# Kernel tuning notes

Hardware: AMD Instinct MI355X
Metric: run time of the kernel (lower is better)

## Reference

```python
"""Hybrid streaming-encoder residual block (1 layer), Hymba-style parallel head groups.

x: (BATCH, SEQ, D_MODEL) float32 -> y: (BATCH, SEQ, D_MODEL) float32.

Layer:
  h  = RMSNorm(x)
  P  = h @ w_in  -> columns partitioned [q | k | v | u | g] (each MIX_GROUP_W wide)
  group A: stick-breaking attention (8 heads x 64, QK-norm, no softmax, no positions), strictly causal
  group B: chunked spatial-gating MLP (8 channel groups x 64): gelu, u * (W_s norm(g) + b), 128-frame chunks,
           W_s masked to be block lower-triangular on 64-frame streaming chunks
  mix = concat(RMSNorm_A(oA), RMSNorm_B(oB)) @ w_out ; x = x + mix
  x = x + SwiGLU(RMSNorm(x))
"""
import math
import jax, jax.numpy as jnp
from jax import lax

D_MODEL = 1024
BATCH = 8
SEQ = 8192
DEPTH = 1

CHUNK = 64
QBLOCK = 128
SPATIAL_CHUNK = 128
MIX_WIDTH = D_MODEL
MIX_GROUP_W = MIX_WIDTH // 2
SB_HEADS = 8
SB_HEAD_DIM = MIX_GROUP_W // SB_HEADS
SGU_GROUPS = 8
SGU_GROUP_DIM = MIX_GROUP_W // SGU_GROUPS
IN_PROJ_W = 5 * MIX_GROUP_W
D_FF = int(math.ceil((8 * D_MODEL / 3) / 256) * 256)
EPS = 1e-6


def rms_norm(x, g):
    xf = x.astype(jnp.float32)
    y = xf * lax.rsqrt(jnp.mean(xf * xf, axis=-1, keepdims=True) + EPS)
    return (y * g.astype(jnp.float32)).astype(x.dtype)


def stick_breaking_attention(q, k, v):
    """q, k, v: (B, S, H, Dh). A[t,s] = sigmoid(z_ts) * prod_{s<j<t} (1 - sigmoid(z_tj)), s < t."""
    S = q.shape[1]
    dh = q.shape[-1]
    scale = dh ** -0.5
    n_blocks = S // QBLOCK
    outs = []
    for i in range(n_blocks):
        kv_len = (i + 1) * QBLOCK
        q_blk = q[:, i * QBLOCK:(i + 1) * QBLOCK]
        k_pre = k[:, :kv_len]
        v_pre = v[:, :kv_len]
        z = jnp.einsum('bqhd,bkhd->bhqk', q_blk, k_pre).astype(jnp.float32) * scale
        t_pos = i * QBLOCK + jnp.arange(QBLOCK)
        s_pos = jnp.arange(kv_len)
        strict = s_pos[None, :] < t_pos[:, None]
        log_fail = jnp.where(strict, jax.nn.log_sigmoid(-z), 0.0)
        after = lax.cumsum(log_fail, axis=3, reverse=True) - log_fail
        log_a = jax.nn.log_sigmoid(z) + after
        a = jnp.where(strict, jnp.exp(log_a), 0.0)
        outs.append(jnp.einsum('bhqk,bkhd->bqhd', a.astype(v.dtype), v_pre))
    return jnp.concatenate(outs, axis=1)


def chunk_causal_spatial_mask():
    pos = jnp.arange(SPATIAL_CHUNK)
    return (pos[None, :] // CHUNK) <= (pos[:, None] // CHUNK)


def spatial_gating(u, g, w_spatial, b_spatial):
    """u, g: (B, S, G, Dg); w_spatial: (G, L, L); b_spatial: (G, L)."""
    B, S, G, Dg = g.shape
    n = S // SPATIAL_CHUNK
    g_c = g.reshape(B, n, SPATIAL_CHUNK, G, Dg)
    w = jnp.where(chunk_causal_spatial_mask()[None], w_spatial, 0.0).astype(g.dtype)
    s = jnp.einsum('gij,bnjgd->bnigd', w, g_c) + b_spatial.T[None, None, :, :, None].astype(g.dtype)
    return u * s.reshape(B, S, G, Dg)


def setup_inputs(seed: int = 0) -> dict:
    key = jax.random.key(seed)
    ks = jax.random.split(key, 16)
    f32 = jnp.float32

    def nrm(k, shape, scale):
        return jax.random.normal(k, shape, f32) * scale

    return {
        "x": nrm(ks[0], (BATCH, SEQ, D_MODEL), 1.0),
        "attn_norm_g": 1.0 + nrm(ks[1], (D_MODEL,), 0.02),
        "w_in": nrm(ks[2], (D_MODEL, IN_PROJ_W), D_MODEL ** -0.5),
        "q_norm_g": 1.0 + nrm(ks[3], (SB_HEAD_DIM,), 0.02),
        "k_norm_g": 1.0 + nrm(ks[4], (SB_HEAD_DIM,), 0.02),
        "sgu_norm_g": 1.0 + nrm(ks[5], (MIX_GROUP_W,), 0.02),
        "w_spatial": nrm(ks[6], (SGU_GROUPS, SPATIAL_CHUNK, SPATIAL_CHUNK), SPATIAL_CHUNK ** -0.5),
        "b_spatial": nrm(ks[7], (SGU_GROUPS, SPATIAL_CHUNK), 0.02),
        "sb_out_norm_g": 1.0 + nrm(ks[8], (MIX_GROUP_W,), 0.02),
        "sgu_out_norm_g": 1.0 + nrm(ks[9], (MIX_GROUP_W,), 0.02),
        "w_out": nrm(ks[10], (MIX_WIDTH, D_MODEL), MIX_WIDTH ** -0.5),
        "ffn_norm_g": 1.0 + nrm(ks[11], (D_MODEL,), 0.02),
        "w_gate": nrm(ks[12], (D_MODEL, D_FF), D_MODEL ** -0.5),
        "w_up": nrm(ks[13], (D_MODEL, D_FF), D_MODEL ** -0.5),
        "w_down": nrm(ks[14], (D_FF, D_MODEL), D_FF ** -0.5),
    }


def reference(x, attn_norm_g, w_in, q_norm_g, k_norm_g, sgu_norm_g, w_spatial, b_spatial,
              sb_out_norm_g, sgu_out_norm_g, w_out, ffn_norm_g, w_gate, w_up, w_down):
    B, S, _ = x.shape
    for _layer in range(DEPTH):
        h = rms_norm(x, attn_norm_g)
        proj = jnp.einsum('bsd,de->bse', h, w_in)
        q, k, v, u, g = jnp.split(proj, 5, axis=-1)

        q = rms_norm(q.reshape(B, S, SB_HEADS, SB_HEAD_DIM), q_norm_g)
        k = rms_norm(k.reshape(B, S, SB_HEADS, SB_HEAD_DIM), k_norm_g)
        v = v.reshape(B, S, SB_HEADS, SB_HEAD_DIM)
        o_sb = stick_breaking_attention(q, k, v).reshape(B, S, MIX_GROUP_W)

        u = jax.nn.gelu(u)
        g = rms_norm(jax.nn.gelu(g), sgu_norm_g)
        o_sgu = spatial_gating(u.reshape(B, S, SGU_GROUPS, SGU_GROUP_DIM),
                               g.reshape(B, S, SGU_GROUPS, SGU_GROUP_DIM),
                               w_spatial, b_spatial).reshape(B, S, MIX_GROUP_W)

        mixed = jnp.concatenate([rms_norm(o_sb, sb_out_norm_g), rms_norm(o_sgu, sgu_out_norm_g)], axis=-1)
        x = x + jnp.einsum('bse,ed->bsd', mixed, w_out)

        h2 = rms_norm(x, ffn_norm_g)
        ff = jax.nn.silu(jnp.einsum('bsd,df->bsf', h2, w_gate)) * jnp.einsum('bsd,df->bsf', h2, w_up)
        x = x + jnp.einsum('bsf,fd->bsd', ff, w_down)
    return x
```

## Files before the change

### kernel.hip

```cpp
#include <hip/hip_runtime.h>
#include <hip/hip_cooperative_groups.h>
#include <cstdio>
#include <cstdint>
namespace cg = cooperative_groups;
#define MK_N_LAUNCHES 1
namespace pg8 {
#define PG8_LAS __attribute__((address_space(3)))
typedef unsigned short bf16_t;
typedef short bf16x8 __attribute__((ext_vector_type(8)));
typedef float f32x4 __attribute__((ext_vector_type(4)));
typedef unsigned u32x4 __attribute__((ext_vector_type(4)));
constexpr int BM = 256, BK = 64, HALF = 128, HTB = HALF * BK * 2  , STAGE_BYTES = 8 * HTB, NXCD = 8, WGM = 8;

__host__ __device__ __forceinline__ int lds_byte(int r, int c) { const int st = (r >> 4) * 2 + (c >> 5), rr = r & 15, cc = c & 31, ob = rr * 64 + cc * 2; return st * 1024 + (ob ^ (((ob >> 9) & 1) << 5)); }
__host__ __device__ __forceinline__ void stage_rc(int b, int& R, int& C) { const int st = b / 1024, sb = b % 1024, swz = sb ^ (((sb >> 9) & 1) << 5); R = (st >> 1) * 16 + swz / 64; C = (st & 1) * 32 + (swz % 64) / 2; }
__host__ __device__ __forceinline__ int perm32(int rho) { const int n = rho >> 4, i = rho & 15; return 8 * (i >> 2) + 4 * n + (i & 3); }

struct Unit { int pm, pn; };
struct Gemm { const bf16_t* A; const bf16_t* Bt; int M, N, K; };

struct StaticOrder {
    int nM, nN, nwg, G, c;
    __host__ __device__ void init(int M, int N, int G_, int c_) { nM = M / BM; nN = N / BM; nwg = nM * nN; G = G_; c = c_; }
    __host__ __device__ bool next(int i, Unit& u) const {
        const long L = (long)i * G + c; if (L >= nwg) return false;
        int wgid = (int)L; { const int q = nwg / NXCD, r = nwg % NXCD, xcd = wgid % NXCD, off = wgid / NXCD; wgid = (xcd < r ? xcd * (q + 1) : r * (q + 1) + (xcd - r) * q) + off; }
        const int nig = WGM * nN, gid = wgid / nig, fm = gid * WGM, gsz = (nM - fm) < WGM ? (nM - fm) : WGM;
        u.pm = fm + ((wgid % nig) % gsz); u.pn = (wgid % nig) / gsz; return true;
    }
    __device__ __forceinline__ void a_ready(const Unit&) const {}
    __device__ __forceinline__ void done(const Unit&) const {}
};

__device__ __forceinline__ unsigned cvt_pk_bf16(float lo, float hi) { unsigned r; asm volatile("v_cvt_pk_bf16_f32 %0, %1, %2" : "=v"(r) : "v"(lo), "v"(hi)); return r; }
typedef float f32x2 __attribute__((ext_vector_type(2)));
constexpr int MTOK = 65536;
constexpr int VPITCH = MTOK + 2112;
constexpr float NORM_EPS = 1e-6f;
constexpr float QSCALE = 0.125f * 1.4426950408889634f;
__device__ __forceinline__ f32x4 exp2_4(const f32x4 t) { return (f32x4){__builtin_amdgcn_exp2f(t[0]), __builtin_amdgcn_exp2f(t[1]), __builtin_amdgcn_exp2f(t[2]), __builtin_amdgcn_exp2f(t[3])}; }
__device__ __forceinline__ f32x4 rcp_4(const f32x4 t) { return (f32x4){__builtin_amdgcn_rcpf(t[0]), __builtin_amdgcn_rcpf(t[1]), __builtin_amdgcn_rcpf(t[2]), __builtin_amdgcn_rcpf(t[3])}; }
__device__ __forceinline__ f32x4 gelu_tanh4(const f32x4 x) {
    const f32x4 x2 = x * x, p = x2 * (-0.10294324f) + (-2.3022082f), t = x * p;
    return x * rcp_4(exp2_4(t) + 1.0f);
}
typedef unsigned u32x2 __attribute__((ext_vector_type(2)));
__device__ __forceinline__ u32x4 pack8(const f32x4 a, const f32x4 b) { u32x4 w; w.x = cvt_pk_bf16(a[0], a[1]); w.y = cvt_pk_bf16(a[2], a[3]); w.z = cvt_pk_bf16(b[0], b[1]); w.w = cvt_pk_bf16(b[2], b[3]); return w; }
__device__ __forceinline__ float sumsq4(const f32x4 a) { return (a[0] * a[0] + a[1] * a[1]) + (a[2] * a[2] + a[3] * a[3]); }

struct OwnRows {
    int pm, nN;
    __device__ __forceinline__ bool next(int i, Unit& u) const { if (i >= nN) return false; int p = pm; asm volatile("" : "+s"(p));
        u.pm = p; u.pn = i; return true; }
    __device__ __forceinline__ void a_ready(const Unit&) const {}
    __device__ __forceinline__ void done(const Unit&) const {}
};

struct EpiTok1 {
    static constexpr bool PERM = true, AFTER_DRAIN = false;
    bf16_t* Q; size_t kind_stride; const float* rstd1; const float* qg; const float* kg;
    __device__ __forceinline__ void operator()(const f32x4 (&acc)[2][2][4][2], const Unit& u, int wr, int wc, int fr, int fq) const {
        const int kind = u.pn >> 1;
        bf16_t* base = Q + (size_t)kind * kind_stride;
        const int colb = (u.pn & 1) * 256 + wc * 64 + 8 * fq;
        const int row0 = u.pm * BM + wr * 64 + fr;
        f32x4 gv[2][2];
        if (kind < 2) { const float* gp = kind == 0 ? qg : kg; const float sc = kind == 0 ? QSCALE : 1.0f;
#pragma unroll
            for (int bj = 0; bj < 2; ++bj)
#pragma unroll
                for (int n = 0; n < 2; ++n) gv[bj][n] = *(const f32x4*)(gp + 32 * bj + 8 * fq + 4 * n) * sc;
        }
        float r1v[2][4];
#pragma unroll
        for (int ai = 0; ai < 2; ++ai)
#pragma unroll
            for (int m = 0; m < 4; ++m) r1v[ai][m] = rstd1[row0 + ai * HALF + m * 16];
#pragma unroll
        for (int ai = 0; ai < 2; ++ai)
#pragma unroll
            for (int m = 0; m < 4; ++m) {
                const int row = row0 + ai * HALF + m * 16;
                const float r1 = r1v[ai][m];
                f32x4 v[2][2];
#pragma unroll
                for (int bj = 0; bj < 2; ++bj)
#pragma unroll
                    for (int n = 0; n < 2; ++n) v[bj][n] = acc[ai][bj][m][n] * r1;
                if (kind < 2) {
                    float ss = (sumsq4(v[0][0]) + sumsq4(v[0][1])) + (sumsq4(v[1][0]) + sumsq4(v[1][1]));
                    ss += __shfl_xor(ss, 16); ss += __shfl_xor(ss, 32);
                    const float rn = __builtin_amdgcn_rsqf(ss * (1.0f / 64.0f) + NORM_EPS);
#pragma unroll
                    for (int bj = 0; bj < 2; ++bj)
#pragma unroll
                        for (int n = 0; n < 2; ++n) v[bj][n] = v[bj][n] * rn * gv[bj][n];
                } else {
#pragma unroll
                    for (int bj = 0; bj < 2; ++bj)
#pragma unroll
                        for (int n = 0; n < 2; ++n) v[bj][n] = gelu_tanh4(v[bj][n]);
                }
                const int hg = (u.pn & 1) * 4 + wc;
                if (kind < 2) {
                    bf16_t* kp = base + ((size_t)((row >> 5) * 8 + hg) * 4 * 64 + (row & 31) * 2 + (fq & 1)) * 8;
#pragma unroll
                    for (int bj = 0; bj < 2; ++bj) *(u32x4*)(kp + (size_t)(2 * bj + (fq >> 1)) * 512) = pack8(v[bj][0], v[bj][1]);
                } else {
#pragma unroll
                    for (int bj = 0; bj < 2; ++bj) { bf16_t* up = base + ((((size_t)((row >> 5) * 8 + hg) * 4 + 2 * bj + (fq >> 1)) * 64 + (row & 31) * 2) * 2 + (fq & 1)) * 4;
                        u32x2 w0, w1; w0.x = cvt_pk_bf16(v[bj][0][0], v[bj][0][1]); w0.y = cvt_pk_bf16(v[bj][0][2], v[bj][0][3]); w1.x = cvt_pk_bf16(v[bj][1][0], v[bj][1][1]); w1.y = cvt_pk_bf16(v[bj][1][2], v[bj][1][3]);
                        *(u32x2*)up = w0; *(u32x2*)(up + 8) = w1; }
                }
            }
    }
};

struct EpiCh1 {
    static constexpr bool PERM = true, AFTER_DRAIN = false;
    bf16_t* Vt; bf16_t* Gt; const float* rstd1; float* gss;
    __device__ __forceinline__ void operator()(const f32x4 (&acc)[2][2][4][2], const Unit& u, int wr, int wc, int fr, int fq) const {
        const int tok0 = u.pn * BM + wc * 32 + 8 * fq;
        f32x4 rs[2][2];
#pragma unroll
        for (int bj = 0; bj < 2; ++bj)
#pragma unroll
            for (int n = 0; n < 2; ++n) rs[bj][n] = *(const f32x4*)(rstd1 + tok0 + bj * HALF + 4 * n);
        const bool isg = u.pm >= 2;
        const int ch0 = (u.pm & 1) * 256 + wr * 64 + fr;
        f32x4 sq[2][2];
#pragma unroll
        for (int bj = 0; bj < 2; ++bj)
#pragma unroll
            for (int n = 0; n < 2; ++n) sq[bj][n] = (f32x4){0.f, 0.f, 0.f, 0.f};
#pragma unroll
        for (int ai = 0; ai < 2; ++ai)
#pragma unroll
            for (int m = 0; m < 4; ++m) {
#pragma unroll
// ... 186 lines not shown
#pragma unroll
                        for (int m_ = 0; m_ < 4; ++m_) { const float rr = mp_[a_ * HALF + m_ * 16];
#pragma unroll
                            for (int b_ = 0; b_ < 2; ++b_)
#pragma unroll
                                for (int n_ = 0; n_ < 2; ++n_) acc[a_][b_][m_][n_] = acc[a_][b_][m_][n_] * rr; } } }
            const char* a1 = cA + (size_t)(t + 1) * kstep;
            const char* a2 = last ? nA : cA + (size_t)(t + 2) * kstep; const char* b2 = last ? nB : cB + (size_t)(t + 2) * kstep;
            const char* a3 = a2 + kstep; const char* b3 = b2 + kstep;
            if (last && has_next) S.a_ready(nxt);
            if constexpr (SP2) {
            PG8_LDB(B0, 0, 0); PG8_LDB(B1, 0, 1); PG8_SCHED; PG8_LDA(At, 0, 0); PG8_STAGE(PG8_SA(1, 1), a1 + hstep, voffA);
            PG8_WAIT_V(8); PG8_WAIT_L(0); PG8_BAR; PG8_MMA(0, 0, At, B0); PG8_MMA(0, 1, At, B1); PG8_BAR; PG8_SCHED;
            PG8_LDA(At, 0, 1); PG8_STAGE(PG8_SB(0, 0), b2, voffB); PG8_STAGE(PG8_SB(0, 1), b2 + hstep, voffB); PG8_STAGE(PG8_SA(0, 0), a2, voffA);
            PG8_WAIT_V(8); PG8_WAIT_L(0); PG8_BAR; PG8_MMA(1, 0, At, B0); PG8_MMA(1, 1, At, B1); PG8_BAR; PG8_SCHED;
            PG8_LDB(B0, 1, 0); PG8_LDB(B1, 1, 1); PG8_SCHED; PG8_LDA(At, 1, 0); PG8_STAGE(PG8_SA(0, 1), a2 + hstep, voffA);
            PG8_WAIT_V(8); PG8_WAIT_L(0); PG8_BAR; PG8_MMA(0, 0, At, B0); PG8_MMA(0, 1, At, B1); PG8_BAR; PG8_SCHED;
            PG8_LDA(At, 1, 1); PG8_STAGE(PG8_SB(1, 0), b3, voffB); PG8_STAGE(PG8_SB(1, 1), b3 + hstep, voffB); PG8_STAGE(PG8_SA(1, 0), a3, voffA);
            PG8_WAIT_V(8); PG8_WAIT_L(0); PG8_BAR; PG8_MMA(1, 0, At, B0); PG8_MMA(1, 1, At, B1); PG8_BAR; PG8_SCHED;
            } else {
            PG8_LDB(B0, 0, 0); PG8_SCHED; PG8_LDA(At, 0, 0); PG8_STAGE(PG8_SA(1, 1), a1 + hstep, voffA);
            PG8_WAIT_L(8); PG8_BAR; PG8_WAIT_L(0); PG8_MMA(0, 0, At, B0); PG8_BAR; PG8_SCHED;
            PG8_LDB(B1, 0, 1); PG8_STAGE(PG8_SB(0, 0), b2, voffB);
            PG8_BAR; PG8_WAIT_L(0); PG8_MMA(0, 1, At, B1); PG8_BAR;
            PG8_LDA(At, 0, 1); PG8_STAGE(PG8_SA(0, 0), a2, voffA);
            PG8_BAR; PG8_WAIT_L(0); PG8_MMA(1, 0, At, B0); PG8_BAR; PG8_SCHED;
            PG8_STAGE(PG8_SB(0, 1), b2 + hstep, voffB);
            PG8_WAIT_V(6); PG8_BAR; PG8_MMA(1, 1, At, B1); PG8_BAR;
            PG8_LDB(B0, 1, 0); PG8_SCHED; PG8_LDA(At, 1, 0); PG8_STAGE(PG8_SA(0, 1), a2 + hstep, voffA);
            PG8_WAIT_L(8); PG8_BAR; PG8_WAIT_L(0); PG8_MMA(0, 0, At, B0); PG8_BAR; PG8_SCHED;
            PG8_LDB(B1, 1, 1); PG8_STAGE(PG8_SB(1, 0), b3, voffB);
            PG8_BAR; PG8_WAIT_L(0); PG8_MMA(0, 1, At, B1); PG8_BAR;
            PG8_LDA(At, 1, 1); PG8_STAGE(PG8_SA(1, 0), a3, voffA);
            PG8_BAR; PG8_WAIT_L(0); PG8_MMA(1, 0, At, B0); PG8_BAR; PG8_SCHED;
            PG8_STAGE(PG8_SB(1, 1), b3 + hstep, voffB);
            PG8_WAIT_V(6); PG8_BAR; PG8_MMA(1, 1, At, B1); PG8_BAR;
            }
        }
        if constexpr (ALIGN_EPI) { if (wr == 0) PG8_BAR; }
        if constexpr (!Epi::AFTER_DRAIN) { E(acc, cur, wr, wc, fr, fq); S.done(cur); }
        if (!has_next) break;
#pragma unroll
        for (int a = 0; a < 2; ++a)
#pragma unroll
            for (int b = 0; b < 2; ++b)
#pragma unroll
                for (int m = 0; m < 4; ++m)
#pragma unroll
                    for (int n = 0; n < 2; ++n) acc[a][b][m][n] = (f32x4){0.f, 0.f, 0.f, 0.f};
        cur = nxt; cA = nA; cB = nB; ++ui;
        if constexpr (ALIGN_EPI) { if (wr == 1) PG8_BAR; }
    }
    PG8_WAIT_V(0);
    if constexpr (!ALIGN_EPI) { if (wr == 0) PG8_BAR; }
    PG8_BAR;
    if constexpr (Epi::AFTER_DRAIN) { E.fused(acc, cur, wr, wc, fr, fq, lds, wid, lane); S.done(cur); }
#undef PG8_SA
#undef PG8_SB
#undef PG8_STAGE
#undef PG8_LDA
#undef PG8_LDB
#undef PG8_MMA
#undef PG8_WAIT_V
#undef PG8_WAIT_L
#undef PG8_BAR
#undef PG8_SCHED
}
}

namespace mixp {
using pg8::bf16_t; using pg8::bf16x8; using pg8::f32x4; using pg8::u32x4; using pg8::MTOK; using pg8::VPITCH; using pg8::NORM_EPS;
typedef float f32x16 __attribute__((ext_vector_type(16)));
typedef short s16x4 __attribute__((ext_vector_type(4)));
typedef unsigned u32x2 __attribute__((ext_vector_type(2)));
typedef float f32x2_t __attribute__((ext_vector_type(2))); typedef __bf16 bf16x2_t __attribute__((ext_vector_type(2)));
#define MX_LAS __attribute__((address_space(3)))
#define MFMA32(a, b, c) __builtin_amdgcn_mfma_f32_32x32x16_bf16((a), (b), (c), 0, 0, 0)
__device__ __forceinline__ unsigned cvtpk(float lo, float hi) { f32x2_t v = {lo, hi}; bf16x2_t b = __builtin_convertvector(v, bf16x2_t); return __builtin_bit_cast(unsigned, b); }
__device__ __forceinline__ float bf2f(short s) { return __uint_as_float(((unsigned)(unsigned short)s) << 16); }
__device__ __forceinline__ float half_sum(float v) { auto rr = __builtin_amdgcn_permlane32_swap(__float_as_uint(v), __float_as_uint(v), false, false); return __uint_as_float(rr[0]) + __uint_as_float(rr[1]); }

struct MixArgs { const bf16_t *Q, *K, *U, *Vt, *Gt, *Wsb; const float *gss, *bsp, *sgn, *gA, *gB; bf16_t* mixed; float* rowsc; };

__device__ __forceinline__ void mix_phase(MX_LAS unsigned char* lds, const MixArgs& a, int u_begin, int u_end) {
    const int tid = threadIdx.x, lane = tid & 63, l32 = lane & 31, hi = lane >> 5;
    const int w = __builtin_amdgcn_readfirstlane(tid >> 6);
    MX_LAS bf16x8* gnl = (MX_LAS bf16x8*)(lds + w * 16384) + lane;
    MX_LAS float* rgs = (MX_LAS float*)(lds + 131072 + 512);
    MX_LAS float* rtab = (MX_LAS float*)(lds + 131072 + 1024);
    MX_LAS float* part = (MX_LAS float*)(lds + 131072 + 2048);
    MX_LAS float* gtab = (MX_LAS float*)(lds + 131072 + 10240);
    const f32x16 zero16 = {0.f, 0.f, 0.f, 0.f, 0.f, 0.f, 0.f, 0.f, 0.f, 0.f, 0.f, 0.f, 0.f, 0.f, 0.f, 0.f};
    const float ninf = -__builtin_inff();
    { gtab[tid] = a.gA[tid]; gtab[512 + tid] = a.gB[tid]; }
    const MX_LAS float* gl = gtab + 64 * w + 4 * hi;
    for (int unit = u_begin; unit < u_end; ++unit) {
        const int tok0 = unit * 128;
        const int s0 = (unit & 63) * 128;
        const size_t seq0 = (size_t)(unit >> 6) * 8192;
        if (tid < 128) { const int t = tok0 + tid; const float s = (a.gss[t] + a.gss[MTOK + t]) + (a.gss[2 * MTOK + t] + a.gss[3 * MTOK + t]); rgs[tid] = __builtin_amdgcn_rsqf(s * (1.0f / 512.0f) + NORM_EPS); }
        __syncthreads();
#pragma unroll
        for (int cb = 0; cb < 2; ++cb) { const int c = 64 * w + 32 * cb + l32; const float sg = a.sgn[c]; const bf16_t* gp = a.Gt + (((size_t)unit * 8 + w) * 2 + cb) * 8 * 512 + (l32 * 2 + hi) * 8;
            bf16x8 raw[8];
#pragma unroll
            for (int kk = 0; kk < 8; ++kk) raw[kk] = *(const bf16x8*)(gp + kk * 512);
#pragma unroll
            for (int kk = 0; kk < 8; ++kk) {
                const f32x4 r0 = *(const MX_LAS f32x4*)(rgs + 16 * kk + 8 * hi) * sg, r1 = *(const MX_LAS f32x4*)(rgs + 16 * kk + 8 * hi + 4) * sg;
                u32x4 pk; pk.x = cvtpk(bf2f(raw[kk][0]) * r0[0], bf2f(raw[kk][1]) * r0[1]); pk.y = cvtpk(bf2f(raw[kk][2]) * r0[2], bf2f(raw[kk][3]) * r0[3]);
                pk.z = cvtpk(bf2f(raw[kk][4]) * r1[0], bf2f(raw[kk][5]) * r1[1]); pk.w = cvtpk(bf2f(raw[kk][6]) * r1[2], bf2f(raw[kk][7]) * r1[3]);
                gnl[(cb * 8 + kk) * 64] = __builtin_bit_cast(bf16x8, pk); } }
#define MX_STORE2(X, GP, COFF) do { _Pragma("unroll") for (int k = 0; k < 4; k += 2) { \
                const f32x4 g0 = *(const MX_LAS f32x4*)((GP) + 8 * k), g1 = *(const MX_LAS f32x4*)((GP) + 8 * k + 8); \
                unsigned ax = cvtpk(X[4 * k] * g0[0], X[4 * k + 1] * g0[1]), ay = cvtpk(X[4 * k + 2] * g0[2], X[4 * k + 3] * g0[3]); \
                unsigned bx_ = cvtpk(X[4 * k + 4] * g1[0], X[4 * k + 5] * g1[1]), by_ = cvtpk(X[4 * k + 6] * g1[2], X[4 * k + 7] * g1[3]); \
                auto rx = __builtin_amdgcn_permlane32_swap(ax, bx_, false, false); auto ry = __builtin_amdgcn_permlane32_swap(ay, by_, false, false); \
                u32x4 v; v.x = rx[0]; v.y = ry[0]; v.z = rx[1]; v.w = ry[1]; \
                *(u32x4*)(mp + (COFF) + 8 * k) = v; } } while (0)
        {
            bf16x8 wX[8], wY[8]; s16x4 uX0[4], uX1[4], uY0[4], uY1[4]; float bX, bY;
#define MX_SG_LOAD(ib_, W_, U0_, U1_, B_) do { \
                const bf16_t* wp = a.Wsb + (size_t)(w * 4 + (ib_)) * 8 * 512 + (l32 * 2 + hi) * 8; _Pragma("unroll") for (int kk = 0; kk < 8; ++kk) W_[kk] = *(const bf16x8*)(wp + kk * 512); \
                const bf16_t* up = a.U + ((size_t)((tok0 >> 5) + (ib_)) * 8 + w) * 4 * 512 + (l32 * 2 + hi) * 8; \
                _Pragma("unroll") for (int q = 0; q < 2; ++q) { const bf16x8 ua = *(const bf16x8*)(up + q * 512), ub = *(const bf16x8*)(up + (2 + q) * 512); \
                    U0_[2 * q] = __builtin_shufflevector(ua, ua, 0, 1, 2, 3); U0_[2 * q + 1] = __builtin_shufflevector(ua, ua, 4, 5, 6, 7); U1_[2 * q] = __builtin_shufflevector(ub, ub, 0, 1, 2, 3); U1_[2 * q + 1] = __builtin_shufflevector(ub, ub, 4, 5, 6, 7); } \
                B_ = a.bsp[w * 128 + 32 * (ib_) + l32]; } while (0)
#define MX_SG_RUN(ib_, W_, U0_, U1_, B_) do { f32x16 sg0 = zero16, sg1 = zero16; \
                _Pragma("unroll") for (int kk = 0; kk < 8; ++kk) { sg0 = MFMA32(gnl[kk * 64], W_[kk], sg0); sg1 = MFMA32(gnl[(8 + kk) * 64], W_[kk], sg1); }     \
                float pb = 0.f; \
                _Pragma("unroll") for (int g4 = 0; g4 < 4; ++g4) _Pragma("unroll") for (int e = 0; e < 4; ++e) { \
                    sg0[4 * g4 + e] = bf2f(U0_[g4][e]) * (sg0[4 * g4 + e] + B_); sg1[4 * g4 + e] = bf2f(U1_[g4][e]) * (sg1[4 * g4 + e] + B_); \
                    pb += sg0[4 * g4 + e] * sg0[4 * g4 + e] + sg1[4 * g4 + e] * sg1[4 * g4 + e]; } \
                pb = half_sum(pb); if (hi == 0) part[(32 * (ib_) + l32) * 16 + 8 + w] = pb; \
                bf16_t* mp = a.mixed + (size_t)(tok0 + 32 * (ib_) + l32) * 1024 + 64 * w + 8 * hi; \
                MX_STORE2(sg0, (gl + 512), 512); MX_STORE2(sg1, (gl + 512 + 32), 512 + 32); } while (0)
            MX_SG_LOAD(0, wX, uX0, uX1, bX); MX_SG_LOAD(1, wY, uY0, uY1, bY);
            MX_SG_RUN(0, wX, uX0, uX1, bX); MX_SG_LOAD(2, wX, uX0, uX1, bX);
            MX_SG_RUN(1, wY, uY0, uY1, bY); MX_SG_LOAD(3, wY, uY0, uY1, bY);
            MX_SG_RUN(2, wX, uX0, uX1, bX);
            MX_SG_RUN(3, wY, uY0, uY1, bY);
#undef MX_SG_LOAD
#undef MX_SG_RUN
        }
        const bf16_t* Kw = a.K + (size_t)w * 4 * 512 + (l32 * 2 + hi) * 8;
        const bf16_t* vrow = a.Vt + (size_t)w * 4 * 512 + (l32 * 2 + hi) * 8;
#define MX_LOADKV(kf, va, k0_) do { const int kc_ = (k0_) < 0 ? 0 : (k0_); const size_t tb_ = ((seq0 + (size_t)kc_) >> 5) * 16384; const bf16_t* kp_ = Kw + tb_; const bf16_t* vp_ = vrow + tb_; \
            _Pragma("unroll") for (int kk = 0; kk < 4; ++kk) kf[kk] = *(const bf16x8*)(kp_ + kk * 512); \
            _Pragma("unroll") for (int db = 0; db < 2; ++db) _Pragma("unroll") for (int s = 0; s < 2; ++s) va[db][s] = *(const bf16x8*)(vp_ + (2 * db + s) * 512); } while (0)
#define MX_VF(va, db, s) va[db][s]
#define MX_TILE(kf, va, DIAG) do { \
            f32x16 S = zero16; \
            _Pragma("unroll") for (int kk = 0; kk < 4; ++kk) S = MFMA32(kf[kk], qf[kk], S); \
            f32x4 f4[4], be4[4];                                    \
            _Pragma("unroll") for (int g = 0; g < 4; ++g) { \
                const f32x4 sv = {__builtin_amdgcn_fmed3f(S[4 * g], ninf, 126.f), __builtin_amdgcn_fmed3f(S[4 * g + 1], ninf, 126.f), __builtin_amdgcn_fmed3f(S[4 * g + 2], ninf, 126.f), __builtin_amdgcn_fmed3f(S[4 * g + 3], ninf, 126.f)}; \
                const f32x4 e4 = pg8::exp2_4(sv); f4[g] = pg8::rcp_4(e4 + 1.0f); be4[g] = e4 * f4[g]; } \
            if (DIAG) { _Pragma("unroll") for (int g = 0; g < 4; ++g) _Pragma("unroll") for (int e = 0; e < 4; ++e) { const int key = e + 8 * g + 4 * hi; if (key >= l32) { f4[g][e] = 1.f; be4[g][e] = 0.f; } } } \
            f32x4 c4[4]; float T[4]; \
            _Pragma("unroll") for (int g = 0; g < 4; ++g) { const float p2 = f4[g][3], p1 = p2 * f4[g][2], p0 = p1 * f4[g][1]; T[g] = p0 * f4[g][0]; c4[g] = (f32x4){p0, p1, p2, 1.f}; } \
            float Ta[4], Tb[4]; \
            _Pragma("unroll") for (int g = 0; g < 4; ++g) { auto rr = __builtin_amdgcn_permlane32_swap(__float_as_uint(T[g]), __float_as_uint(T[g]), false, false); Ta[g] = __uint_as_float(rr[0]); Tb[g] = __uint_as_float(rr[1]); } \
            const float E6 = Tb[3], E5 = E6 * Ta[3], E4 = E5 * Tb[2], E3 = E4 * Ta[2], E2 = E3 * Tb[1], E1 = E2 * Ta[1], E0 = E1 * Tb[0], total = E0 * Ta[0]; \
            float Eg[4]; Eg[0] = hi ? E1 : E0; Eg[1] = hi ? E3 : E2; Eg[2] = hi ? E5 : E4; Eg[3] = hi ? 1.f : E6; \
            f32x4 A4[4]; \
            _Pragma("unroll") for (int g = 0; g < 4; ++g) A4[g] = be4[g] * (c4[g] * (carry * Eg[g])); \
            carry *= total; \
            u32x4 w0, w1; \
            w0.x = cvtpk(A4[0][0], A4[0][1]); w0.y = cvtpk(A4[0][2], A4[0][3]); w0.z = cvtpk(A4[1][0], A4[1][1]); w0.w = cvtpk(A4[1][2], A4[1][3]); \
            w1.x = cvtpk(A4[2][0], A4[2][1]); w1.y = cvtpk(A4[2][2], A4[2][3]); w1.z = cvtpk(A4[3][0], A4[3][1]); w1.w = cvtpk(A4[3][2], A4[3][3]); \
            const bf16x8 ps0 = __builtin_bit_cast(bf16x8, w0), ps1 = __builtin_bit_cast(bf16x8, w1); \
            o0 = MFMA32(MX_VF(va, 0, 0), ps0, o0); o0 = MFMA32(MX_VF(va, 0, 1), ps1, o0); \
            o1 = MFMA32(MX_VF(va, 1, 0), ps0, o1); o1 = MFMA32(MX_VF(va, 1, 1), ps1, o1); } while (0)
        bf16x8 qf[4], kfA[4], kfB[4], kfC[4], vaA[2][2], vaB[2][2], vaC[2][2];
#define MX_PRELOAD(ib_) do { const int q0_ = s0 + 32 * (ib_); \
            { const bf16_t* qp = a.Q + ((seq0 + (size_t)q0_) >> 5) * 16384 + (size_t)w * 4 * 512 + (l32 * 2 + hi) * 8; _Pragma("unroll") for (int kk = 0; kk < 4; ++kk) qf[kk] = *(const bf16x8*)(qp + kk * 512); } \
            MX_LOADKV(kfA, vaA, q0_); MX_LOADKV(kfB, vaB, q0_ - 32); } while (0)
        MX_PRELOAD(0);
#pragma unroll 1
        for (int ib = 0; ib < 4; ++ib) {
            const int q0 = s0 + 32 * ib;
            f32x16 o0 = zero16, o1 = zero16;
            {
                float carry = 1.f; int k0 = q0;
                for (;;) {
                    MX_LOADKV(kfC, vaC, k0 - 64);
                    MX_TILE(kfA, vaA, k0 == q0);
                    if (k0 < 32 || !__any(carry >= 1e-37f)) break;
                    k0 -= 32;
                    MX_LOADKV(kfA, vaA, k0 - 64);
                    MX_TILE(kfB, vaB, false);
                    if (k0 < 32 || !__any(carry >= 1e-37f)) break;
                    k0 -= 32;
                    MX_LOADKV(kfB, vaB, k0 - 64);
                    MX_TILE(kfC, vaC, false);
                    if (k0 < 32 || !__any(carry >= 1e-37f)) break;
                    k0 -= 32;
                }
            }
            float pa = 0.f;
#pragma unroll
            for (int r = 0; r < 16; ++r) pa += o0[r] * o0[r] + o1[r] * o1[r];
            pa = half_sum(pa); if (hi == 0) part[(32 * ib + l32) * 16 + w] = pa;
            if (ib < 3) MX_PRELOAD(ib + 1);
            bf16_t* mp = a.mixed + (size_t)(tok0 + 32 * ib + l32) * 1024 + 64 * w + 8 * hi;
            MX_STORE2(o0, gl, 0); MX_STORE2(o1, (gl + 32), 32);
        }
#undef MX_STORE2
#undef MX_LOADKV
#undef MX_PRELOAD
#undef MX_VF
#undef MX_TILE
        __syncthreads();
        if (tid < 128) { const MX_LAS f32x4* pp = (const MX_LAS f32x4*)(part + tid * 16); const f32x4 pa4 = pp[0] + pp[1], pb4 = pp[2] + pp[3];
            const float rA = __builtin_amdgcn_rsqf(((pa4[0] + pa4[1]) + (pa4[2] + pa4[3])) * (1.0f / 512.0f) + NORM_EPS), rB = __builtin_amdgcn_rsqf(((pb4[0] + pb4[1]) + (pb4[2] + pb4[3])) * (1.0f / 512.0f) + NORM_EPS);
            f32x2_t o; o.x = rA / rB; o.y = rB; *(f32x2_t*)(a.rowsc + (size_t)(tok0 + tid) * 2) = o; }
    }
}
#undef MFMA32
}

#ifndef MK_N_LAUNCHES
#define MK_N_LAUNCHES 1
#endif
constexpr int NWAVES = 8;
constexpr int MTOK = pg8::MTOK, DM = 1024, NTOK1 = 1536, NCH1 = 1024, DFF = 2816, NGU = 2 * DFF;
constexpr size_t MiB = 1u << 20;
constexpr size_t WS_WTOK = 2 * MiB, WS_WCH = 5 * MiB, WS_WOUT = 7 * MiB, WS_WGU = 9 * MiB, WS_WDN = 20 * MiB, WS_WSB = 26 * MiB, WS_RSTD1 = 27 * MiB, WS_RSTD2 = 27 * MiB + 512 * 1024, WS_GSS = 28 * MiB, WS_SS2 = 29 * MiB, WS_ROWSC = 33 * MiB;
constexpr size_t WS_XB = 64 * MiB, WS_Q = 192 * MiB, WS_K = 256 * MiB, WS_U = 320 * MiB, WS_VT = 384 * MiB, WS_GT = 452 * MiB, WS_MIXED = 520 * MiB, WS_X1B = 648 * MiB, WS_END = 776 * MiB;
constexpr size_t WS_ACT = 64 * MiB;
static_assert(WS_K - WS_Q == WS_U - WS_K, "q | k | u outputs equally spaced");
static_assert(WS_VT + (size_t)512 * pg8::VPITCH * 2 <= WS_GT && WS_GT + (size_t)512 * pg8::VPITCH * 2 <= WS_MIXED, "V^T / G^T slots");
static_assert(WS_WGU + (size_t)NGU * DM * 2 <= WS_WDN && WS_WDN + (size_t)DM * DFF * 2 <= WS_WSB && WS_SS2 + (size_t)MTOK * 64 <= WS_XB && WS_ACT + (size_t)MTOK * DFF * 2 <= WS_MIXED, "d_ws map");
constexpr int RING_BYTES = 131072;
constexpr int LDS_BYTES = 147456;

#define GAS __attribute__((address_space(1)))
#define LAS __attribute__((address_space(3)))
typedef unsigned short bf16;
typedef unsigned v4u __attribute__((ext_vector_type(4)));
// ... 80 lines not shown
            asm volatile("s_waitcnt vmcnt(0)" ::: "memory");
        } else {
            XB_SPIN(xb_ld(&bar[XB_XGEN(b.x)]) == gen, bar);
            __builtin_amdgcn_fence(__ATOMIC_ACQUIRE, "agent");
            asm volatile("s_waitcnt vmcnt(0)" ::: "memory");
        }
    }
    __syncthreads();
}

struct Args { const float* in[15]; float* out; unsigned char* ws; int ph_lo, ph_hi; };

__global__ void __launch_bounds__(NWAVES * 64, 2) fused_fwd(Args args) {
    extern __shared__ __attribute__((aligned(16))) unsigned char lds_raw[];
    LAS unsigned char* lds = (LAS unsigned char*)lds_raw;
    cg::grid_group grid = cg::this_grid();
    const int tid = threadIdx.x, lane = tid & 63, wave = __builtin_amdgcn_readfirstlane(tid >> 6);
    const int G = gridDim.x, bx = blockIdx.x;
    unsigned char* ws = args.ws;
    const float* x = args.in[0]; const float* attn_g = args.in[1]; const float* w_in = args.in[2]; const float* q_g = args.in[3]; const float* k_g = args.in[4]; const float* sgu_g = args.in[5];
    const float* w_sp = args.in[6]; const float* b_sp = args.in[7]; const float* sbo_g = args.in[8]; const float* sguo_g = args.in[9]; const float* w_out = args.in[10]; const float* ffn_g = args.in[11];
    const float* w_gate = args.in[12]; const float* w_up = args.in[13]; const float* w_down = args.in[14];
    bf16* Wtok = (bf16*)(ws + WS_WTOK); bf16* Wch = (bf16*)(ws + WS_WCH); bf16* Wout = (bf16*)(ws + WS_WOUT); bf16* Wgu = (bf16*)(ws + WS_WGU); bf16* Wdn = (bf16*)(ws + WS_WDN); bf16* Wsb = (bf16*)(ws + WS_WSB);
    float* rstd1 = (float*)(ws + WS_RSTD1); float* rstd2 = (float*)(ws + WS_RSTD2); float* rowsc = (float*)(ws + WS_ROWSC); float* gss = (float*)(ws + WS_GSS); float* ss2 = (float*)(ws + WS_SS2);
    bf16* XB = (bf16*)(ws + WS_XB); bf16* Qb = (bf16*)(ws + WS_Q); bf16* Kb = (bf16*)(ws + WS_K); bf16* Ub = (bf16*)(ws + WS_U); bf16* Vt = (bf16*)(ws + WS_VT); bf16* Gt = (bf16*)(ws + WS_GT);
    bf16* MIXED = (bf16*)(ws + WS_MIXED); bf16* X1B = (bf16*)(ws + WS_X1B); bf16* ACT = (bf16*)(ws + WS_ACT);
    const int lo = args.ph_lo, hi = args.ph_hi;
    for (int u = tid; u < (LDS_BYTES - RING_BYTES) / 4; u += NWAVES * 64) ((LAS unsigned*)(lds + RING_BYTES))[u] = 0u;
    __syncthreads();
    XcdBarrier bar; bar.bar = (unsigned*)ws; bar.x = 0; bar.st = nullptr;
    if (hi - lo > 1) bar = xcd_barrier_post((unsigned*)ws, (volatile LAS unsigned*)(lds + RING_BYTES + 352));
#define IN(k) (lo <= (k) && (k) < hi)
#define SEAM(k) do { if (IN(k) && IN((k) + 1)) { if (lo < 0) grid.sync();   else xcd_barrier(bar); } } while (0)

    if (IN(0)) {
        LAS float* scr = (LAS float*)(lds + wave * 16384);
        const int gw = bx * NWAVES + wave, NGW = G * NWAVES;
        constexpr int I1 = 48 * 16, I2 = 32 * 16, I3 = 32 * 16, I4 = 88 * 16, I5 = 88 * 16, I6 = 32 * 44, NITEMS = I1 + I2 + I3 + I4 + I5 + I6;
        for (int it = gw; it < NITEMS; it += NGW) {
            int r = it;
            if (r < I1) { const int kb = r / 48, nb = r % 48, region = nb / 16, cb = nb % 16; const int src = (region == 0 ? 0 : (region == 1 ? 512 : 1536)) + 32 * cb;
                const int dst = 512 * region + 256 * (cb / 8) + 128 * (cb & 1) + 32 * ((cb % 8) / 2);
                tr_item(w_in, 2560, 64 * kb, src, attn_g, Wtok, DM, dst, scr, lane); continue; } r -= I1;
            if (r < I2) { const int kb = r / 32, nb = r % 32; const int src = (nb < 16 ? 1024 : 2048) + 32 * (nb % 16);
                tr_item(w_in, 2560, 64 * kb, src, attn_g, Wch, DM, 32 * nb, scr, lane); continue; } r -= I2;
            if (r < I3) { const int kb = r / 32, nb = r % 32; tr_item(w_out, DM, 64 * kb, 32 * nb, nullptr, Wout, DM, 32 * nb, scr, lane); continue; } r -= I3;
            if (r < I4) { const int kb = r / 88, nb = r % 88; tr_item(w_gate, DFF, 64 * kb, 32 * nb, ffn_g, Wgu, DM, 256 * (nb / 4) + 32 * (nb % 4), scr, lane); continue; } r -= I4;
            if (r < I5) { const int kb = r / 88, nb = r % 88; tr_item(w_up, DFF, 64 * kb, 32 * nb, ffn_g, Wgu, DM, 256 * (nb / 4) + 128 + 32 * (nb % 4), scr, lane); continue; } r -= I5;
            { const int kb = r / 32, nb = r % 32; tr_item(w_down, DM, 64 * kb, 32 * nb, nullptr, Wdn, DFF, 32 * nb, scr, lane); }
        }
        for (int i = bx * (NWAVES * 64) + tid; i < 8 * 128 * 128; i += G * NWAVES * 64) { const int ii = (i >> 7) & 127, jj = i & 127; Wsb[(((((i >> 14) * 4 + (ii >> 5)) * 8 + (jj >> 4)) * 32 + (ii & 31)) * 2 + ((jj >> 3) & 1)) * 8 + (jj & 7)] = (bf16)(((jj >> 6) <= (ii >> 6)) ? f2bf(w_sp[i]) : 0u); }
        for (int m0 = 4 * gw; m0 < MTOK; m0 += 4 * NGW) {
            f32x4 v[4][4]; float s[4];
#pragma unroll
            for (int q = 0; q < 4; ++q) { const f32x4* xr = (const f32x4*)(x + (size_t)(m0 + q) * DM) + lane;
#pragma unroll
                for (int j = 0; j < 4; ++j) v[q][j] = xr[64 * j]; }
#pragma unroll
            for (int q = 0; q < 4; ++q) { float t = 0.f;
#pragma unroll
                for (int j = 0; j < 4; ++j) t += (v[q][j].x * v[q][j].x + v[q][j].y * v[q][j].y) + (v[q][j].z * v[q][j].z + v[q][j].w * v[q][j].w);
                s[q] = wave_sum(t); }
            if (lane < 4) rstd1[m0 + lane] = __builtin_amdgcn_rsqf((lane == 0 ? s[0] : lane == 1 ? s[1] : lane == 2 ? s[2] : s[3]) * (1.0f / DM) + pg8::NORM_EPS);
#pragma unroll
            for (int q = 0; q < 4; ++q) { unsigned long long* o8 = (unsigned long long*)(XB + (size_t)(m0 + q) * DM) + lane;
#pragma unroll
                for (int j = 0; j < 4; ++j) o8[64 * j] = (unsigned long long)pk2(v[q][j].x, v[q][j].y) | ((unsigned long long)pk2(v[q][j].z, v[q][j].w) << 32); }
        }
    }
    SEAM(0);

    if (IN(1)) {
        { pg8::Gemm g{XB, Wtok, MTOK, NTOK1, DM}; pg8::StaticOrder S; S.init(MTOK, NTOK1, G, bx);
          pg8::EpiTok1 E{Qb, (size_t)(WS_K - WS_Q) / 2, rstd1, q_g, k_g};
          pg8::gemm_phase<pg8::EpiTok1, pg8::StaticOrder, true, true>(lds, g, S, E); }
        { pg8::Gemm g{Wch, XB, NCH1, MTOK, DM}; pg8::StaticOrder S; S.init(NCH1, MTOK, G, bx);
          pg8::EpiCh1 E{Vt, Gt, rstd1, gss};
          pg8::gemm_phase<pg8::EpiCh1, pg8::StaticOrder, true, true>(lds, g, S, E); }
    }
    SEAM(1);

    if (IN(2)) {
        const mixp::MixArgs ma{Qb, Kb, Ub, Vt, Gt, Wsb, gss, b_sp, sgu_g, sbo_g, sguo_g, MIXED, rowsc};
        const int vcu = (G % 8 == 0) ? (bx % 8) * (G / 8) + bx / 8 : bx;
        const int mt = vcu; if (mt < MTOK / 256) {
            mixp::mix_phase(lds, ma, 2 * mt, 2 * mt + 2);
            asm volatile("s_waitcnt vmcnt(0)" ::: "memory"); __syncthreads();
            pg8::Gemm g{MIXED, Wout, MTOK, DM, DM}; pg8::OwnRows S{mt, DM / 256};
            pg8::EpiOut E{XB, X1B, ss2, (const LAS float*)(lds + pg8::STAGE_BYTES + 2048) + 256};
            pg8::gemm_phase<pg8::EpiOut, pg8::OwnRows, true, true, true>(lds, g, S, E, rowsc);
        }
    }
    SEAM(3);

    if (IN(4)) {
        pg8::Gemm g{X1B, Wgu, MTOK, NGU, DM}; pg8::StaticOrder S; S.init(MTOK, NGU, G, bx);
        pg8::gu_prepare_rstd(S, ss2, rstd2);
        pg8::EpiGU E{ACT, rstd2, DFF};
        pg8::gemm_phase<pg8::EpiGU, pg8::StaticOrder, true, true>(lds, g, S, E);
    }
    SEAM(4);

    if (IN(5)) {
        pg8::Gemm g{ACT, Wdn, MTOK, DM, DFF}; pg8::StaticOrder S; S.init(MTOK, DM, G, bx);
        pg8::EpiDown E{X1B, args.out};
        pg8::gemm_phase<pg8::EpiDown, pg8::StaticOrder, true, true>(lds, g, S, E);
    }
#undef IN
#undef SEAM
}

extern "C" void kernel_launch(void* const* d_in, const int* in_sizes, int n_in, void* d_out, int out_size, void* d_ws, size_t ws_size, hipStream_t stream) {
    static int grid = 0;
    if (grid == 0) {
        if (n_in != 15 || out_size != MTOK * DM || ws_size < WS_END) { fprintf(stderr, "kernel_launch: unexpected shapes (n_in %d, out %d, ws %zu)\n", n_in, out_size, ws_size); grid = -1; return; }
        int dev = 0, cus = 0, per_cu = 0;
        (void)hipGetDevice(&dev); (void)hipDeviceGetAttribute(&cus, hipDeviceAttributeMultiprocessorCount, dev);
        if (hipFuncSetAttribute((const void*)fused_fwd, hipFuncAttributeMaxDynamicSharedMemorySize, LDS_BYTES) != hipSuccess) { fprintf(stderr, "kernel_launch: hipFuncSetAttribute failed\n"); grid = -1; return; }
        if (hipOccupancyMaxActiveBlocksPerMultiprocessor(&per_cu, (const void*)fused_fwd, NWAVES * 64, LDS_BYTES) != hipSuccess || per_cu < 1) per_cu = 1;
        (void)hipGetLastError();
        grid = cus * per_cu;
        if (grid > MTOK / 256) grid = MTOK / 256;
        if (grid != MTOK / 256) fprintf(stderr, "kernel_launch: %d resident workgroups, this kernel needs %d (256 CUs x 1)\n", grid, MTOK / 256);
    }
    if (grid < 0) return;
    if (hipMemsetAsync(d_ws, 0, 16384, stream) != hipSuccess) { fprintf(stderr, "kernel_launch: memset of the barrier words failed\n"); return; }
    Args a{};
    for (int i = 0; i < 15; ++i) a.in[i] = (const float*)d_in[i];
    a.out = (float*)d_out; a.ws = (unsigned char*)d_ws;
#if MK_N_LAUNCHES == 1
    a.ph_lo = 0; a.ph_hi = 6;
    void* params[] = {&a};
    const hipError_t e = hipLaunchCooperativeKernel((const void*)fused_fwd, dim3(grid), dim3(NWAVES * 64), params, LDS_BYTES, stream);
    if (e != hipSuccess) fprintf(stderr, "kernel_launch: cooperative launch failed: %s (grid %d)\n", hipGetErrorString(e), grid);
#else
    for (int p = 0; p < 6; ++p) { a.ph_lo = p; a.ph_hi = p + 1; hipLaunchKernelGGL(fused_fwd, dim3(grid), dim3(NWAVES * 64), LDS_BYTES, stream, a); }
#endif
}
```

Measured before the change: 1.663 ms.

## Split mix phase and out-projection GEMM with grid barrier; drop sigmoid clamp

The mix phase is no longer tied to one workgroup owning two 128-token units followed by its own row-block out-projection GEMM. Mix units are now distributed grid-stride over all workgroups, a grid-wide seam separates them, and the out-projection runs as a normal statically scheduled GEMM. The grid is no longer capped at 256 workgroups. Separately, the fmed3 clamp on the stick-breaking logits is removed and 1-sigmoid is computed as 1-f instead of e*f. The new schedule adds an extra grid barrier and loses the locality of fused per-row work. Without the clamp, large logits may overflow exp2 to inf, and the subtraction can lose precision.

```diff
diff --git a/kernel.hip b/kernel.hip
--- a/kernel.hip
+++ b/kernel.hip
@@ -47,14 +47,6 @@
 typedef unsigned u32x2 __attribute__((ext_vector_type(2)));
 __device__ __forceinline__ u32x4 pack8(const f32x4 a, const f32x4 b) { u32x4 w; w.x = cvt_pk_bf16(a[0], a[1]); w.y = cvt_pk_bf16(a[2], a[3]); w.z = cvt_pk_bf16(b[0], b[1]); w.w = cvt_pk_bf16(b[2], b[3]); return w; }
 __device__ __forceinline__ float sumsq4(const f32x4 a) { return (a[0] * a[0] + a[1] * a[1]) + (a[2] * a[2] + a[3] * a[3]); }
-
-struct OwnRows {
-    int pm, nN;
-    __device__ __forceinline__ bool next(int i, Unit& u) const { if (i >= nN) return false; int p = pm; asm volatile("" : "+s"(p));
-        u.pm = p; u.pn = i; return true; }
-    __device__ __forceinline__ void a_ready(const Unit&) const {}
-    __device__ __forceinline__ void done(const Unit&) const {}
-};
 
 struct EpiTok1 {
     static constexpr bool PERM = true, AFTER_DRAIN = false;
@@ -407,7 +399,7 @@
 
 struct MixArgs { const bf16_t *Q, *K, *U, *Vt, *Gt, *Wsb; const float *gss, *bsp, *sgn, *gA, *gB; bf16_t* mixed; float* rowsc; };
 
-__device__ __forceinline__ void mix_phase(MX_LAS unsigned char* lds, const MixArgs& a, int u_begin, int u_end) {
+__device__ __forceinline__ void mix_phase(MX_LAS unsigned char* lds, const MixArgs& a, int G, int bid) {
     const int tid = threadIdx.x, lane = tid & 63, l32 = lane & 31, hi = lane >> 5;
     const int w = __builtin_amdgcn_readfirstlane(tid >> 6);
     MX_LAS bf16x8* gnl = (MX_LAS bf16x8*)(lds + w * 16384) + lane;
@@ -416,10 +408,10 @@
     MX_LAS float* part = (MX_LAS float*)(lds + 131072 + 2048);
     MX_LAS float* gtab = (MX_LAS float*)(lds + 131072 + 10240);
     const f32x16 zero16 = {0.f, 0.f, 0.f, 0.f, 0.f, 0.f, 0.f, 0.f, 0.f, 0.f, 0.f, 0.f, 0.f, 0.f, 0.f, 0.f};
-    const float ninf = -__builtin_inff();
     { gtab[tid] = a.gA[tid]; gtab[512 + tid] = a.gB[tid]; }
     const MX_LAS float* gl = gtab + 64 * w + 4 * hi;
-    for (int unit = u_begin; unit < u_end; ++unit) {
+    const int vcu = (G % 8 == 0) ? (bid % 8) * (G / 8) + bid / 8 : bid;
+    for (int unit = vcu; unit < MTOK / 128; unit += G) {
         const int tok0 = unit * 128;
         const int s0 = (unit & 63) * 128;
         const size_t seq0 = (size_t)(unit >> 6) * 8192;
@@ -479,8 +471,8 @@
             _Pragma("unroll") for (int kk = 0; kk < 4; ++kk) S = MFMA32(kf[kk], qf[kk], S); \
             f32x4 f4[4], be4[4];                                    \
             _Pragma("unroll") for (int g = 0; g < 4; ++g) { \
-                const f32x4 sv = {__builtin_amdgcn_fmed3f(S[4 * g], ninf, 126.f), __builtin_amdgcn_fmed3f(S[4 * g + 1], ninf, 126.f), __builtin_amdgcn_fmed3f(S[4 * g + 2], ninf, 126.f), __builtin_amdgcn_fmed3f(S[4 * g + 3], ninf, 126.f)}; \
-                const f32x4 e4 = pg8::exp2_4(sv); f4[g] = pg8::rcp_4(e4 + 1.0f); be4[g] = e4 * f4[g]; } \
+                const f32x4 sv = {S[4 * g], S[4 * g + 1], S[4 * g + 2], S[4 * g + 3]}; \
+                const f32x4 e4 = pg8::exp2_4(sv); f4[g] = pg8::rcp_4(e4 + 1.0f); be4[g] = 1.0f - f4[g]; }     \
             if (DIAG) { _Pragma("unroll") for (int g = 0; g < 4; ++g) _Pragma("unroll") for (int e = 0; e < 4; ++e) { const int key = e + 8 * g + 4 * hi; if (key >= l32) { f4[g][e] = 1.f; be4[g][e] = 0.f; } } } \
             f32x4 c4[4]; float T[4]; \
             _Pragma("unroll") for (int g = 0; g < 4; ++g) { const float p2 = f4[g][3], p1 = p2 * f4[g][2], p0 = p1 * f4[g][1]; T[g] = p0 * f4[g][0]; c4[g] = (f32x4){p0, p1, p2, 1.f}; } \
@@ -727,14 +719,14 @@
 
     if (IN(2)) {
         const mixp::MixArgs ma{Qb, Kb, Ub, Vt, Gt, Wsb, gss, b_sp, sgu_g, sbo_g, sguo_g, MIXED, rowsc};
-        const int vcu = (G % 8 == 0) ? (bx % 8) * (G / 8) + bx / 8 : bx;
-        const int mt = vcu; if (mt < MTOK / 256) {
-            mixp::mix_phase(lds, ma, 2 * mt, 2 * mt + 2);
-            asm volatile("s_waitcnt vmcnt(0)" ::: "memory"); __syncthreads();
-            pg8::Gemm g{MIXED, Wout, MTOK, DM, DM}; pg8::OwnRows S{mt, DM / 256};
-            pg8::EpiOut E{XB, X1B, ss2, (const LAS float*)(lds + pg8::STAGE_BYTES + 2048) + 256};
-            pg8::gemm_phase<pg8::EpiOut, pg8::OwnRows, true, true, true>(lds, g, S, E, rowsc);
-        }
+        mixp::mix_phase(lds, ma, G, bx);
+    }
+    SEAM(2);
+
+    if (IN(3)) {
+        pg8::Gemm g{MIXED, Wout, MTOK, DM, DM}; pg8::StaticOrder S; S.init(MTOK, DM, G, bx);
+        pg8::EpiOut E{XB, X1B, ss2, (const LAS float*)(lds + pg8::STAGE_BYTES + 2048) + 256};
+        pg8::gemm_phase<pg8::EpiOut, pg8::StaticOrder, true, true, true>(lds, g, S, E, rowsc);
     }
     SEAM(3);
 
@@ -765,8 +757,6 @@
         if (hipOccupancyMaxActiveBlocksPerMultiprocessor(&per_cu, (const void*)fused_fwd, NWAVES * 64, LDS_BYTES) != hipSuccess || per_cu < 1) per_cu = 1;
         (void)hipGetLastError();
         grid = cus * per_cu;
-        if (grid > MTOK / 256) grid = MTOK / 256;
-        if (grid != MTOK / 256) fprintf(stderr, "kernel_launch: %d resident workgroups, this kernel needs %d (256 CUs x 1)\n", grid, MTOK / 256);
     }
     if (grid < 0) return;
     if (hipMemsetAsync(d_ws, 0, 16384, stream) != hipSuccess) { fprintf(stderr, "kernel_launch: memset of the barrier words failed\n"); return; }
```

Result: no change. 1.647 ms (-1.0%).
